# Kernel tuning notes

Measured on AMD Instinct MI355X. Metric: run time of the kernel, lower is better.

Reference implementation:

```python
import numpy as np
import jax, jax.numpy as jnp
from jax import lax

D_MODEL = 2048
BATCH = 4
SEQ = 2048
DEPTH = 1

MEM_LEN = 256
NSA_HEADS = 16
NSA_GROUPS = 4
NSA_REP = NSA_HEADS // NSA_GROUPS
NSA_DK = 128
NSA_DV = 128
CMP_LEN = 32
CMP_STRIDE = 16
CMP_HIDDEN = 1024
SEL_LEN = 64
SEL_TOPK = 16
WIN = 512
WIN_QB = 128
SEL_QB = 32
RET_HEADS = 8
RET_DK = 128
RET_DV = 256
RET_CHUNK = 128
ROPE_BASE = 10000.0
X_HEADS = 4
X_DH = 128
D_FF = 4 * D_MODEL
EPS = 1e-6
NEG = -1e30
NSA_Q = NSA_HEADS * NSA_DK
NSA_KW = NSA_GROUPS * NSA_DK
NSA_VW = NSA_GROUPS * NSA_DV
NSA_GATE = NSA_HEADS * 3
RET_QK = RET_HEADS * RET_DK
RET_V = RET_HEADS * RET_DV
IN_SIZES = (NSA_Q, NSA_KW, NSA_VW, NSA_KW, NSA_VW, NSA_KW, NSA_VW, NSA_GATE,
            RET_QK, RET_QK, RET_V, RET_V, D_MODEL, D_MODEL)
IN_WIDTH = sum(IN_SIZES)


def rmsnorm(x, w):
    xf = x.astype(jnp.float32)
    y = xf * lax.rsqrt(jnp.mean(xf * xf, axis=-1, keepdims=True) + EPS)
    return (y * w.astype(jnp.float32)).astype(x.dtype)


def masked_softmax(s, mask):
    p = jax.nn.softmax(jnp.where(mask, s, NEG), axis=-1)
    return p * mask


def split_in(z):
    offs = np.cumsum(np.array(IN_SIZES))[:-1]
    return jnp.split(z, offs, axis=-1)


def nsa_compress(k, pe, w1, w2):
    B, T, G, d = k.shape
    n_cmp = (T - CMP_LEN) // CMP_STRIDE + 1
    idx = np.arange(n_cmp)[:, None] * CMP_STRIDE + np.arange(CMP_LEN)[None, :]
    blk = k[:, idx] + pe[None, None, :, None, :]
    blk = blk.transpose(0, 1, 3, 2, 4).reshape(B, n_cmp, G, CMP_LEN * d)
    return jax.nn.silu(blk @ w1) @ w2


def cmp_attention(q, kc, vc):
    T, n_cmp = q.shape[1], kc.shape[1]
    s = jnp.einsum('btgrd,bcgd->bgrtc', q, kc).astype(jnp.float32) * (NSA_DK ** -0.5)
    t = jnp.arange(T)
    end = jnp.arange(n_cmp) * CMP_STRIDE + CMP_LEN - 1
    mask = end[None, :] <= t[:, None]
    p = masked_softmax(s, mask)
    o = jnp.einsum('bgrtc,bcgd->btgrd', p.astype(vc.dtype), vc)
    return o, p


def select_blocks(p_cmp, T):
    n_cmp = p_cmp.shape[-1]
    n_sel = T // SEL_LEN
    cs = np.arange(n_cmp) * CMP_STRIDE
    js = np.arange(n_sel) * SEL_LEN
    ov = ((cs[:, None] < js[None, :] + SEL_LEN) & (cs[:, None] + CMP_LEN > js[None, :])).astype(np.float32)
    imp = jnp.einsum('bgrtc,cj->bgtj', p_cmp, jnp.asarray(ov))
    t = jnp.arange(T)
    cur = t // SEL_LEN
    j = jnp.arange(n_sel)
    forced = (j[None, :] == 0) | (j[None, :] == cur[:, None]) | (j[None, :] == cur[:, None] - 1)
    future = j[None, :] > cur[:, None]
    imp = jnp.where(forced, jnp.inf, jnp.where(future, -jnp.inf, imp))
    _, idx = lax.top_k(imp, min(SEL_TOPK, n_sel))
    return idx


def sel_attention(q, ks, vs, idx):
    B, T, G, R, d = q.shape
    dv = vs.shape[-1]
    n_sel = T // SEL_LEN
    n = idx.shape[-1]
    kb = ks.reshape(B, n_sel, SEL_LEN, G, d).transpose(0, 3, 1, 2, 4).reshape(B * G, n_sel, SEL_LEN, d)
    vb = vs.reshape(B, n_sel, SEL_LEN, G, dv).transpose(0, 3, 1, 2, 4).reshape(B * G, n_sel, SEL_LEN, dv)
    nq = T // SEL_QB
    qx = q.reshape(B, nq, SEL_QB, G, R, d).transpose(1, 0, 2, 3, 4, 5)
    ix = idx.reshape(B * G, nq, SEL_QB, n).transpose(1, 0, 2, 3)
    gather = jax.vmap(lambda tab, ii: tab[ii])

    def one(args):
        qb, ib, start = args
        kg = gather(kb, ib).reshape(B, G, SEL_QB, n * SEL_LEN, d)
        vg = gather(vb, ib).reshape(B, G, SEL_QB, n * SEL_LEN, dv)
        s = jnp.einsum('bqgrd,bgqkd->bgrqk', qb, kg).astype(jnp.float32) * (NSA_DK ** -0.5)
        tq = start + jnp.arange(SEL_QB)
        tk = (ib.reshape(B, G, SEL_QB, n)[..., None] * SEL_LEN + jnp.arange(SEL_LEN)).reshape(B, G, SEL_QB, n * SEL_LEN)
        mask = (tk <= tq[None, None, :, None])[:, :, None]
        p = masked_softmax(s, mask)
        return jnp.einsum('bgrqk,bgqkd->bqgrd', p.astype(vg.dtype), vg)

    o = lax.map(one, (qx, ix, jnp.arange(nq) * SEL_QB))
    return o.transpose(1, 0, 2, 3, 4, 5).reshape(B, T, G, R, dv)


def win_attention(q, kw, vw):
    B, T, G, R, d = q.shape
    nb = T // WIN_QB
    P = WIN // WIN_QB

    def band(x):
        xp = jnp.pad(x, ((0, 0), (WIN, 0), (0, 0), (0, 0))).reshape(B, nb + P, WIN_QB, G, x.shape[-1])
        return jnp.concatenate([xp[:, j:j + nb] for j in range(P + 1)], axis=2)

    kb, vb = band(kw), band(vw)
    qb = q.reshape(B, nb, WIN_QB, G, R, d)
    s = jnp.einsum('bnqgrd,bnkgd->bgrnqk', qb, kb).astype(jnp.float32) * (NSA_DK ** -0.5)
    blk = jnp.arange(nb)[:, None] * WIN_QB
    tq = blk + jnp.arange(WIN_QB)[None, :]
    tk = blk - WIN + jnp.arange((P + 1) * WIN_QB)[None, :]
    diff = tq[:, :, None] - tk[:, None, :]
    mask = (diff >= 0) & (diff < WIN) & (tk[:, None, :] >= 0)
    p = masked_softmax(s, mask)
    o = jnp.einsum('bgrnqk,bnkgd->bnqgrd', p.astype(vb.dtype), vb)
    return o.reshape(B, T, G, R, vw.shape[-1])


def rotary(x):
    T, d = x.shape[1], x.shape[-1]
    inv = ROPE_BASE ** (-jnp.arange(0, d, 2, dtype=jnp.float32) / d)
    ang = jnp.arange(T, dtype=jnp.float32)[:, None] * inv[None, :]
    cos, sin = jnp.cos(ang)[None, :, None, :], jnp.sin(ang)[None, :, None, :]
    xf = x.astype(jnp.float32)
    x1, x2 = xf[..., 0::2], xf[..., 1::2]
    return jnp.stack([x1 * cos - x2 * sin, x1 * sin + x2 * cos], axis=-1).reshape(xf.shape)


def retention(q, k, v, gn_w):
    B, T, H, dk = q.shape
    dv = v.shape[-1]
    C = RET_CHUNK
    nc = T // C
    qf = rotary(q)
    kf = rotary(k) * (dk ** -0.5)
    log_g = jnp.log1p(-jnp.exp2(-5.0 - jnp.arange(H, dtype=jnp.float32)))
    i = jnp.arange(C, dtype=jnp.float32)
    rel = i[:, None] - i[None, :]
    decay = jnp.where(rel >= 0, jnp.exp(log_g[:, None, None] * jnp.maximum(rel, 0.0)), 0.0)
    qc = qf.reshape(B, nc, C, H, dk)
    kc = kf.reshape(B, nc, C, H, dk)
    vc = v.astype(jnp.float32).reshape(B, nc, C, H, dv)
    s = jnp.einsum('bnchd,bnmhd->bhncm', qc, kc) * decay[:, None]
    o_intra = jnp.einsum('bhncm,bnmhe->bnche', s, vc)
    w_k = jnp.exp(log_g[:, None] * (C - 1 - i)[None, :])
    kv = jnp.einsum('bnmhd,bnmhe,hm->nbhde', kc, vc, w_k)
    g_chunk = jnp.exp(log_g * C)

    def step(state, kv_n):
        return state * g_chunk[None, :, None, None] + kv_n, state

    _, prev = lax.scan(step, jnp.zeros((B, H, dk, dv), jnp.float32), kv)
    w_q = jnp.exp(log_g[:, None] * (i + 1.0)[None, :])
    o_inter = jnp.einsum('bnchd,nbhde->bnche', qc, prev) * w_q.T[None, None, :, :, None]
    o = (o_intra + o_inter).reshape(B, T, H, dv)
    mu = jnp.mean(o, axis=-1, keepdims=True)
    var = jnp.mean(jnp.square(o - mu), axis=-1, keepdims=True)
    o = ((o - mu) * lax.rsqrt(var + EPS)).reshape(B, T, H * dv) * gn_w.astype(jnp.float32)
    return o.astype(v.dtype)


def hybrid_layer(h, mem, attn_norm_w, w_in, cmp_pe_k, cmp_w1_k, cmp_w2_k, cmp_pe_v, cmp_w1_v, cmp_w2_v,
                 w_a, ret_gn_w, w_b, w_out, x_norm_w, mem_norm_w, wq_x, wk_x, wv_x, wo_x,
                 mlp_norm_w, w_up, w_down):
    B, T, _ = h.shape
    G, R = NSA_GROUPS, NSA_REP
    n = rmsnorm(h, attn_norm_w)
    (q_n, k_c, v_c, k_s, v_s, k_w, v_w, g_nsa,
     q_r, k_r, v_r, g_r, gate_a, gate_b) = split_in(n @ w_in)
    q_n = q_n.reshape(B, T, G, R, NSA_DK)
    kv = lambda a, d: a.reshape(B, T, G, d)
    kc = nsa_compress(kv(k_c, NSA_DK), cmp_pe_k, cmp_w1_k, cmp_w2_k)
    vc = nsa_compress(kv(v_c, NSA_DV), cmp_pe_v, cmp_w1_v, cmp_w2_v)
    o_cmp, p_cmp = cmp_attention(q_n, kc, vc)
    idx = select_blocks(p_cmp, T)
    o_sel = sel_attention(q_n, kv(k_s, NSA_DK), kv(v_s, NSA_DV), idx)
    o_win = win_attention(q_n, kv(k_w, NSA_DK), kv(v_w, NSA_DV))
    g3 = jax.nn.sigmoid(g_nsa).reshape(B, T, G, R, 3)
    o_nsa = (g3[..., 0:1] * o_cmp + g3[..., 1:2] * o_sel + g3[..., 2:3] * o_win).reshape(B, T, NSA_HEADS * NSA_DV)
    o_ret = retention(q_r.reshape(B, T, RET_HEADS, RET_DK), k_r.reshape(B, T, RET_HEADS, RET_DK),
                      v_r.reshape(B, T, RET_HEADS, RET_DV), ret_gn_w)
    o_ret = jax.nn.silu(g_r) * o_ret
    merged = jax.nn.sigmoid(gate_a) * (o_nsa @ w_a) + jax.nn.sigmoid(gate_b) * (o_ret @ w_b)
    h = h + merged @ w_out
    nx = rmsnorm(h, x_norm_w)
    m = rmsnorm(mem, mem_norm_w)
    qx = (nx @ wq_x).reshape(B, T, X_HEADS, X_DH)
    kx = (m @ wk_x).reshape(B, m.shape[1], X_HEADS, X_DH)
    vx = (m @ wv_x).reshape(B, m.shape[1], X_HEADS, X_DH)
    sx = jnp.einsum('bthd,bmhd->bhtm', qx, kx).astype(jnp.float32) * (X_DH ** -0.5)
    px = jax.nn.softmax(sx, axis=-1).astype(vx.dtype)
    ox = jnp.einsum('bhtm,bmhd->bthd', px, vx).reshape(B, T, X_HEADS * X_DH)
    h = h + ox @ wo_x
    nm = rmsnorm(h, mlp_norm_w)
    h = h + jnp.square(jax.nn.relu(nm @ w_up)) @ w_down
    return h


def setup_inputs(seed: int = 0) -> dict:
    key = jax.random.key(seed)
    ks = iter(jax.random.split(key, 32))
    L = DEPTH
    f32 = jnp.float32

    def w(shape, fan_in):
        return jax.random.normal(next(ks), shape, f32) * (fan_in ** -0.5)

    def gain(shape):
        return 1.0 + 0.1 * jax.random.normal(next(ks), shape, f32)

    return {
        "x": jax.random.normal(next(ks), (BATCH, SEQ, D_MODEL), f32),
        "mem": jax.random.normal(next(ks), (BATCH, MEM_LEN, D_MODEL), f32),
        "attn_norm_w": gain((L, D_MODEL)),
        "w_in": w((L, D_MODEL, IN_WIDTH), D_MODEL),
        "cmp_pe_k": 0.02 * jax.random.normal(next(ks), (L, CMP_LEN, NSA_DK), f32),
        "cmp_w1_k": w((L, CMP_LEN * NSA_DK, CMP_HIDDEN), CMP_LEN * NSA_DK),
        "cmp_w2_k": w((L, CMP_HIDDEN, NSA_DK), CMP_HIDDEN),
        "cmp_pe_v": 0.02 * jax.random.normal(next(ks), (L, CMP_LEN, NSA_DV), f32),
        "cmp_w1_v": w((L, CMP_LEN * NSA_DV, CMP_HIDDEN), CMP_LEN * NSA_DV),
        "cmp_w2_v": w((L, CMP_HIDDEN, NSA_DV), CMP_HIDDEN),
        "w_a": w((L, NSA_HEADS * NSA_DV, D_MODEL), NSA_HEADS * NSA_DV),
        "ret_gn_w": gain((L, RET_V)),
        "w_b": w((L, RET_V, D_MODEL), RET_V),
        "w_out": w((L, D_MODEL, D_MODEL), D_MODEL),
        "x_norm_w": gain((L, D_MODEL)),
        "mem_norm_w": gain((L, D_MODEL)),
        "wq_x": w((L, D_MODEL, X_HEADS * X_DH), D_MODEL),
        "wk_x": w((L, D_MODEL, X_HEADS * X_DH), D_MODEL),
        "wv_x": w((L, D_MODEL, X_HEADS * X_DH), D_MODEL),
        "wo_x": w((L, X_HEADS * X_DH, D_MODEL), X_HEADS * X_DH),
# ... rest of the reference not shown
```

## Files before the change

kernel.hip:

```cpp
#include <hip/hip_runtime.h>
#include <hip/hip_cooperative_groups.h>
#include <cstdio>
namespace cg = cooperative_groups;

#ifndef ONE_LAUNCH
#define ONE_LAUNCH 1
#endif

#define DI __device__ __forceinline__
typedef unsigned short bfr;
using bf16x8 = __attribute__((ext_vector_type(8))) short;
using s16x4 = __attribute__((ext_vector_type(4))) short;
using f32x16 = __attribute__((ext_vector_type(16))) float;
using u32x4 = __attribute__((ext_vector_type(4))) unsigned;
#define MFMA(a, b, c) __builtin_amdgcn_mfma_f32_32x32x16_bf16((a), (b), (c), 0, 0, 0)

constexpr int DM = 2048, SEQ = 2048, NTOK = 8192;
constexpr int ZS = 15488;
constexpr int ZC_Q = 0, ZC_KC = 2048, ZC_VC = 2560, ZC_KS = 3072, ZC_VS = 3584, ZC_KW = 4096, ZC_VW = 4608,
              ZC_QR = 5120, ZC_KR = 6144, ZC_VR = 7168, ZC_GR = 9216, ZC_GA = 11264, ZC_GB = 13312, ZC_GN = 15360;
constexpr int NPHASE = 16;

constexpr int ZSP = 15616;
constexpr size_t SZ_WINT = (size_t)ZSP * 2048 * 2;
constexpr size_t SZ_ACT = (size_t)NTOK * 2048 * 2;
constexpr size_t OFF_WINT = 0;
constexpr size_t OFF_N = OFF_WINT + SZ_WINT;
constexpr size_t OFF_MERGED = OFF_WINT;
constexpr size_t OFF_ORET = OFF_N;
constexpr size_t OFF_WUPT = 0;
constexpr size_t OFF_WDOWNT = SZ_ACT;
constexpr size_t OFF_Z = OFF_N + SZ_ACT;
constexpr size_t SZ_Z = (size_t)NTOK * ZS * 2;
constexpr size_t OFF_HID = OFF_Z;
constexpr size_t OFF_H = OFF_Z + (size_t)NTOK * 8192 * 2;
constexpr size_t OFF_NX = OFF_H + (size_t)NTOK * 2048 * 4;
constexpr size_t OFF_QX = OFF_NX + SZ_ACT;
constexpr size_t OFF_OX = OFF_QX + (size_t)NTOK * 512 * 2;
static_assert(OFF_OX + (size_t)NTOK * 512 * 2 <= OFF_Z + SZ_Z, "alias overflow");
constexpr size_t OFF_ZC = OFF_Z + SZ_Z;
constexpr size_t OFF_MN = OFF_ZC + (size_t)NTOK * 2048 * 2;
constexpr size_t OFF_W1T = OFF_MN + (size_t)1024 * 2048 * 2;
constexpr size_t OFF_W2T = OFF_W1T + (size_t)2 * 1024 * 4096 * 2;
constexpr size_t OFF_WAT = OFF_W2T + (size_t)2 * 128 * 1024 * 2;
constexpr size_t OFF_WBT = OFF_WAT + (size_t)2048 * 2048 * 2;
constexpr size_t OFF_WOUTT = OFF_WBT + (size_t)2048 * 2048 * 2;
constexpr size_t OFF_WQT = OFF_WOUTT + (size_t)2048 * 2048 * 2;
constexpr size_t OFF_WKT = OFF_WQT + (size_t)512 * 2048 * 2;
constexpr size_t OFF_WVT = OFF_WKT + (size_t)512 * 2048 * 2;
constexpr size_t OFF_WOT = OFF_WVT + (size_t)512 * 2048 * 2;
constexpr size_t OFF_ROPE = OFF_WOT + (size_t)512 * 2048 * 2;
constexpr size_t OFF_HIDC = OFF_ROPE + (size_t)2048 * 64 * 8;
constexpr size_t OFF_KCVC = OFF_HIDC + (size_t)2 * 2048 * 1024 * 2;
constexpr size_t OFF_SELM = OFF_KCVC + (size_t)2 * 2048 * 128 * 2;
constexpr size_t OFF_ONSA = OFF_SELM + (size_t)16 * 2048 * 4;
constexpr size_t OFF_KX = OFF_ONSA + SZ_ACT;
constexpr size_t OFF_VX = OFF_KX + (size_t)1024 * 512 * 2;
constexpr size_t OFF_RSTAT = OFF_VX + (size_t)1024 * 512 * 2;
constexpr size_t OFF_CTR = OFF_RSTAT + (size_t)NTOK * 8 * 2 * 2 * 4;
constexpr size_t OFF_BAR = OFF_CTR + 256;
constexpr size_t OFF_ROWSS = OFF_BAR + 256;
constexpr size_t WS_END = OFF_ROWSS + (size_t)2 * NTOK * 4;

struct Params {
  const float *x, *mem, *attn_norm_w, *w_in, *pe_k, *w1k, *w2k, *pe_v, *w1v, *w2v, *w_a, *gn_w, *w_b, *w_out, *x_norm_w,
      *mem_norm_w, *wq, *wk, *wv, *wo, *mlp_norm_w, *w_up, *w_down, *final_norm_w;
  float* out;
  char* ws;
  int ph_lo, ph_hi;
  int dbg, pad;
};

constexpr int NTHR = 512;
constexpr int SMEM_BYTES = 131072;
__device__ const float ROPE_INV[64] = {1.0f, 0.865964353f, 0.749894261f, 0.649381638f, 0.562341332f, 0.486967534f, 0.421696514f, 0.365174115f, 0.316227764f, 0.273841977f, 0.237137377f, 0.2053525f, 0.177827939f, 0.153992653f, 0.133352131f, 0.115478203f, 0.100000001f, 0.0865964293f, 0.0749894157f, 0.0649381652f, 0.0562341325f, 0.0486967526f, 0.0421696529f, 0.0365174115f, 0.0316227749f, 0.0273841973f, 0.0237137377f, 0.0205352511f, 0.0177827943f, 0.0153992651f, 0.0133352149f, 0.0115478206f, 0.00999999978f, 0.00865964312f, 0.00749894185f, 0.00649381615f, 0.00562341325f, 0.00486967526f, 0.00421696482f, 0.00365174119f, 0.00316227763f, 0.00273841969f, 0.00237137359f, 0.00205352483f, 0.00177827943f, 0.00153992651f, 0.00133352145f, 0.0011547819f, 0.00100000005f, 0.000865964335f, 0.000749894243f, 0.000649381662f, 0.000562341302f, 0.000486967532f, 0.000421696517f, 0.000365174143f, 0.000316227757f, 0.000273841957f, 0.00023713737f, 0.00020535251f, 0.00017782794f, 0.000153992645f, 0.00013335215f, 0.0001154782f};

DI unsigned pack2(float a, float b) {
  typedef float f2 __attribute__((ext_vector_type(2)));
  typedef __bf16 b2 __attribute__((ext_vector_type(2)));
  f2 v = {a, b};
  b2 r = __builtin_convertvector(v, b2);
  return __builtin_bit_cast(unsigned, r);
}
DI float bflo(unsigned u) { return __uint_as_float(u << 16); }
DI float bfhi(unsigned u) { return __uint_as_float(u & 0xffff0000u); }
DI void st_bf4(bfr* p, float a, float b, float c, float d) {
  uint2 v; v.x = pack2(a, b); v.y = pack2(c, d);
  *(uint2*)p = v;
}
DI float wave_sum(float v) {
#pragma unroll
  for (int o = 32; o > 0; o >>= 1) v += __shfl_xor(v, o);
  return v;
}
DI float sigmoidf_(float x) { return __builtin_amdgcn_rcpf(1.f + __expf(-x)); }
DI int crow(int i, int h) { return (i & 3) + 8 * (i >> 2) + 4 * h; }
DI bf16x8 pack8(const f32x16& x, int s) {
  unsigned a = pack2(x[8 * s], x[8 * s + 1]), b = pack2(x[8 * s + 2], x[8 * s + 3]), c = pack2(x[8 * s + 4], x[8 * s + 5]),
           d = pack2(x[8 * s + 6], x[8 * s + 7]);
  typedef unsigned u4 __attribute__((ext_vector_type(4)));
  u4 v = {a, b, c, d};
  return __builtin_bit_cast(bf16x8, v);
}
DI s16x4 tr_read(const bfr* p) {
  return __builtin_amdgcn_ds_read_tr16_b64_v4i16((__attribute__((address_space(3))) s16x4*)(p));
}

struct TJob { const float* src; bfr* dst; int K, N, ntn, perm; const float* kscale; };
DI TJob get_tjob(const Params& p, int j) {
  TJob t;
  char* ws = p.ws;
  switch (j) {
    case 0: t = {p.w_in, (bfr*)(ws + OFF_WINT), 2048, 15408, 122, 1, nullptr}; break;
    case 1: t = {p.wk, (bfr*)(ws + OFF_WKT), 2048, 512, 4, 0, nullptr}; break;
    case 2: t = {p.wv, (bfr*)(ws + OFF_WVT), 2048, 512, 4, 0, nullptr}; break;
    case 3: t = {p.w1k, (bfr*)(ws + OFF_W1T), 4096, 1024, 8, 0, nullptr}; break;
    case 4: t = {p.w1v, (bfr*)(ws + OFF_W1T) + (size_t)1024 * 4096, 4096, 1024, 8, 0, nullptr}; break;
    case 5: t = {p.w2k, (bfr*)(ws + OFF_W2T), 1024, 128, 1, 0, nullptr}; break;
    case 6: t = {p.w2v, (bfr*)(ws + OFF_W2T) + (size_t)128 * 1024, 1024, 128, 1, 0, nullptr}; break;
    case 7: t = {p.w_a, (bfr*)(ws + OFF_WAT), 2048, 2048, 16, 0, nullptr}; break;
    case 8: t = {p.w_b, (bfr*)(ws + OFF_WBT), 2048, 2048, 16, 0, nullptr}; break;
    case 9: t = {p.w_out, (bfr*)(ws + OFF_WOUTT), 2048, 2048, 16, 0, nullptr}; break;
    case 10: t = {p.wq, (bfr*)(ws + OFF_WQT), 2048, 512, 4, 0, p.x_norm_w}; break;
    case 11: t = {p.wo, (bfr*)(ws + OFF_WOT), 512, 2048, 16, 0, nullptr}; break;
    case 12: t = {p.w_up, (bfr*)(ws + OFF_WUPT), 2048, 8192, 64, 0, p.mlp_norm_w}; break;
    default: t = {p.w_down, (bfr*)(ws + OFF_WDOWNT), 8192, 2048, 16, 0, nullptr}; break;
  }
  return t;
}
DI int tjob_tiles(int j) {
  switch (j) {
    case 0: return 122 * 16;
    case 1: case 2: return 4 * 16;
    case 3: case 4: return 8 * 32;
    case 5: case 6: return 1 * 8;
    case 7: case 8: case 9: return 16 * 16;
    case 10: return 4 * 16;
    case 11: return 16 * 4;
    case 12: return 64 * 16;
    default: return 16 * 64;
  }
}
struct TrRegs { float4 v[8]; };
DI void tr_load(const TJob& t, int tile, TrRegs& rg, const int tid) {
// ... 574 lines not shown
    }
#pragma unroll
    for (int dt = 0; dt < 4; ++dt)
#pragma unroll
      for (int sub = 0; sub < 2; ++sub)
#pragma unroll
        for (int st = 0; st < 2; ++st) {
          const int key0 = 32 * sub + 16 * st + 4 * h;
          const bfr* vp = Vs + (key0 + q4) * VP + 32 * dt + 16 * blk + 4 * p4;
          const s16x4 lo = tr_read(vp);
          const s16x4 hi = tr_read(vp + 8 * VP);
          const bf16x8 vf = __builtin_shufflevector(lo, hi, 0, 1, 2, 3, 4, 5, 6, 7);
          o[dt] = MFMA(vf, pf[sub][st], o[dt]);
        }
    j = jn;
  }

  if (MODE == MODE_SEL && p.dbg) return;
  const size_t mrow = (size_t)(b * SEQ + tq);
  if (MODE == MODE_WIN || MODE == MODE_SEL) {
    const float inv = (l_run > 0.f) ? 1.f / l_run : 0.f;
    const float gate = bflo(z[mrow * ZS + ZC_GN + head * 3 + (MODE == MODE_WIN ? 2 : 1)]);
    bfr* orow = (bfr*)(ws + OFF_ONSA) + mrow * 2048 + head * 128;
    const float sc = inv * gate;
#pragma unroll
    for (int dt = 0; dt < 4; ++dt)
#pragma unroll
      for (int g = 0; g < 4; ++g) {
        bfr* dst = orow + 32 * dt + 8 * g + 4 * h;
        float a = o[dt][4 * g] * sc, bb = o[dt][4 * g + 1] * sc, c = o[dt][4 * g + 2] * sc, d = o[dt][4 * g + 3] * sc;
        if (MODE == MODE_SEL) {
          const uint2 old = *(const uint2*)dst;
          a += bflo(old.x); bb += bfhi(old.x); c += bflo(old.y); d += bfhi(old.y);
        }
        st_bf4(dst, a, bb, c, d);
      }
  } else if (MODE == MODE_X) {
    const float inv = 1.f / l_run;
    bfr* orow = (bfr*)(ws + OFF_OX) + mrow * 512 + head * 128;
#pragma unroll
    for (int dt = 0; dt < 4; ++dt)
#pragma unroll
      for (int g = 0; g < 4; ++g)
        st_bf4(orow + 32 * dt + 8 * g + 4 * h, o[dt][4 * g] * inv, o[dt][4 * g + 1] * inv, o[dt][4 * g + 2] * inv,
               o[dt][4 * g + 3] * inv);
  } else {
    float sm = 0.f, sq = 0.f;
#pragma unroll
    for (int dt = 0; dt < 4; ++dt)
#pragma unroll
      for (int i = 0; i < 16; ++i) { sm += o[dt][i]; sq += o[dt][i] * o[dt][i]; }
    sm += __shfl_xor(sm, 32);
    sq += __shfl_xor(sq, 32);
    if (h == 0) *(float2*)((float*)(ws + OFF_RSTAT) + ((mrow * 8 + head) * 2 + vh) * 2) = make_float2(sm, sq);
    bfr* orow = (bfr*)(ws + OFF_ORET) + mrow * 2048 + head * 256 + vh * 128;
#pragma unroll
    for (int dt = 0; dt < 4; ++dt)
#pragma unroll
      for (int g = 0; g < 4; ++g)
        st_bf4(orow + 32 * dt + 8 * g + 4 * h, o[dt][4 * g], o[dt][4 * g + 1], o[dt][4 * g + 2], o[dt][4 * g + 3]);
  }
}

DI void ret_finish_row(const Params& p, int row, const int t) {
  char* ws = p.ws;
  const bfr* z = (const bfr*)(ws + OFF_Z);
  const int col = t * 8, head = t >> 5;
  const float4 st = *(const float4*)((const float*)(ws + OFF_RSTAT) + ((size_t)row * 8 + head) * 4);
  const float mu = (st.x + st.z) * (1.f / 256.f);
  const float var = fmaxf((st.y + st.w) * (1.f / 256.f) - mu * mu, 0.f);
  const float rstd = rsqrtf(var + 1e-6f);
  bfr* op = (bfr*)(ws + OFF_ORET) + (size_t)row * 2048 + col;
  const u32x4 ov = *(const u32x4*)op;
  const u32x4 gv = *(const u32x4*)(z + (size_t)row * ZS + ZC_GR + col);
  const float4 w0 = *(const float4*)(p.gn_w + col), w1 = *(const float4*)(p.gn_w + col + 4);
  u32x4 res;
  res[0] = pack2((bflo(ov[0]) - mu) * rstd * w0.x * bflo(gv[0]), (bfhi(ov[0]) - mu) * rstd * w0.y * bfhi(gv[0]));
  res[1] = pack2((bflo(ov[1]) - mu) * rstd * w0.z * bflo(gv[1]), (bfhi(ov[1]) - mu) * rstd * w0.w * bfhi(gv[1]));
  res[2] = pack2((bflo(ov[2]) - mu) * rstd * w1.x * bflo(gv[2]), (bfhi(ov[2]) - mu) * rstd * w1.y * bfhi(gv[2]));
  res[3] = pack2((bflo(ov[3]) - mu) * rstd * w1.z * bflo(gv[3]), (bfhi(ov[3]) - mu) * rstd * w1.w * bfhi(gv[3]));
  *(u32x4*)op = res;
}

DI void cmp_item(const Params& p, int item, char* smem, const int tid) {
  bfr* Ks = (bfr*)smem;
  float* impw = (float*)(smem + 128 * KP * 2);
  const int w = tid >> 6, lane = tid & 63, r = lane & 31, h = lane >> 5;
  char* ws = p.ws;
  const bfr* z = (const bfr*)(ws + OFF_Z);
  const int tb = item >> 4, bg = item & 15, b = bg >> 2, grp = bg & 3;
  const int t0 = tb * 64, ti = 32 * (w >> 2) + r, tq = t0 + ti, hw = w & 3, head = grp * 4 + hw;
  const bfr* qrow = z + (size_t)(b * SEQ + tq) * ZS + ZC_Q + head * 128;
  const bfr* kc = (const bfr*)(ws + OFF_KCVC) + (size_t)((b * 4 + grp) * 128) * 128;
  const bfr* vc = kc + (size_t)2048 * 128;
  bf16x8 qf[8];
#pragma unroll
  for (int s = 0; s < 8; ++s) qf[s] = *(const bf16x8*)(qrow + 16 * s + 8 * h);
  u32x4 reg[4];
#pragma unroll
  for (int i = 0; i < 4; ++i) {
    const int c = tid + 512 * i, row = c >> 4, cc = c & 15;
    reg[i] = *(const u32x4*)(kc + row * 128 + cc * 8);
  }
  __syncthreads();
#pragma unroll
  for (int i = 0; i < 4; ++i) {
    const int c = tid + 512 * i, row = c >> 4, cc = c & 15;
    *(u32x4*)(Ks + row * KP + cc * 8) = reg[i];
  }
  __syncthreads();
  f32x16 s[4];
#pragma unroll
  for (int kt = 0; kt < 4; ++kt) {
#pragma unroll
    for (int i = 0; i < 16; ++i) s[kt][i] = 0.f;
#pragma unroll
    for (int ss = 0; ss < 8; ++ss) {
      const bf16x8 kf = *(const bf16x8*)(Ks + (32 * kt + r) * KP + 16 * ss + 8 * h);
      s[kt] = MFMA(kf, qf[ss], s[kt]);
    }
  }
  const float csc = 0.08838834764831845f * 1.4426950408889634f;
  float mx = -INFINITY;
#pragma unroll
  for (int kt = 0; kt < 4; ++kt)
#pragma unroll
    for (int i = 0; i < 16; ++i) {
      const int c = 32 * kt + crow(i, h);
      const bool ok = (c * 16 + 31 <= tq) && (c < 127);
      s[kt][i] = ok ? s[kt][i] * csc : -INFINITY;
      mx = fmaxf(mx, s[kt][i]);
    }
  mx = fmaxf(mx, __shfl_xor(mx, 32));
  const float muse = (mx == -INFINITY) ? 0.f : mx;
  float ls = 0.f;
#pragma unroll
  for (int kt = 0; kt < 4; ++kt)
#pragma unroll
    for (int i = 0; i < 16; ++i) {
      s[kt][i] = __builtin_amdgcn_exp2f(s[kt][i] - muse);
      ls += s[kt][i];
    }
  ls += __shfl_xor(ls, 32);
  const float inv = (ls > 0.f) ? 1.f / ls : 0.f;
#pragma unroll
  for (int kt = 0; kt < 4; ++kt)
#pragma unroll
    for (int i = 0; i < 16; ++i) s[kt][i] *= inv;
  float plast[16];
#pragma unroll
  for (int kt = 0; kt < 4; ++kt)
#pragma unroll
    for (int g = 0; g < 4; ++g) plast[kt * 4 + g] = __shfl_xor(s[kt][4 * g + 3], 32);
#pragma unroll
  for (int kt = 0; kt < 4; ++kt)
#pragma unroll
    for (int g = 0; g < 4; ++g) {
      const int slot = kt * 4 + g;
      const float sum4 = s[kt][4 * g] + s[kt][4 * g + 1] + s[kt][4 * g + 2] + s[kt][4 * g + 3];
      const float prevl = (slot > 0) ? plast[slot > 0 ? slot - 1 : 0] : 0.f;
      const float add = h ? plast[slot] : prevl;
      impw[(hw * 64 + ti) * 32 + 8 * kt + 2 * g + h] = sum4 + add;
    }
  bf16x8 pf[4][2];
#pragma unroll
  for (int kt = 0; kt < 4; ++kt) { pf[kt][0] = pack8(s[kt], 0); pf[kt][1] = pack8(s[kt], 1); }
// ... 143 lines not shown
              const float sc = (n0 >= ZC_KR) ? 0.08838834764831845f : 1.f;
              epi8_foreach(acc, m0, n0, wr, wc, fr, fq, [&](int m, int n, const f32x4& v0, const f32x4& v1) {
                const int t = m & 2047, i0 = (n & 127) >> 1;
                const float* rp = rope + (size_t)(t * 64 + i0) * 2;
                const f32x4 c01 = *(const f32x4*)rp, c23 = *(const f32x4*)(rp + 4);
                f32x4 a0, a1;
                a0[0] = (v0[0] * c01[0] - v0[1] * c01[1]) * sc; a0[1] = (v0[0] * c01[1] + v0[1] * c01[0]) * sc;
                a0[2] = (v0[2] * c01[2] - v0[3] * c01[3]) * sc; a0[3] = (v0[2] * c01[3] + v0[3] * c01[2]) * sc;
                a1[0] = (v1[0] * c23[0] - v1[1] * c23[1]) * sc; a1[1] = (v1[0] * c23[1] + v1[1] * c23[0]) * sc;
                a1[2] = (v1[2] * c23[2] - v1[3] * c23[3]) * sc; a1[3] = (v1[2] * c23[3] + v1[3] * c23[2]) * sc;
                st_bf8(z + (size_t)m * ZS + n, a0, a1);
              });
            } else if (n0 < ZC_GA) {
              epi8_foreach(acc, m0, n0, wr, wc, fr, fq, [&](int m, int n, const f32x4& v0, const f32x4& v1) {
                f32x4 a0, a1;
#pragma unroll
                for (int j = 0; j < 4; ++j) { a0[j] = v0[j] * sigmoidf_(v0[j]); a1[j] = v1[j] * sigmoidf_(v1[j]); }
                st_bf8(z + (size_t)m * ZS + n, a0, a1);
              });
            } else {
              epi8_foreach(acc, m0, n0, wr, wc, fr, fq, [&](int m, int n, const f32x4& v0, const f32x4& v1) {
                if (n >= ZS) return;
                f32x4 a0, a1;
#pragma unroll
                for (int j = 0; j < 4; ++j) { a0[j] = sigmoidf_(v0[j]); a1[j] = sigmoidf_(v1[j]); }
                st_bf8(z + (size_t)m * ZS + n, a0, a1);
              });
            }
          });
      }
      {
        const int nunits = 32 * 61;
        const int nlong = (nunits % G == 0) ? 0 : nunits % G;
        const int nshort = G - nlong;
        const int sb_ = bid - nlong;
        if (sb_ >= 0) {
          for (int u = sb_; u < 32; u += nshort) {
            f32x16 acc[1][4];
            acc_zero<1>(acc);
            const int which = u >> 4, mt = (u & 15) >> 2, nt = u & 3;
            const int m0 = mt * 256, n0 = nt * 128;
            PlainPtr af{(const bfr*)(ws + OFF_MN) + (size_t)m0 * 2048, 2048};
            PlainPtr bf{(const bfr*)(ws + (which ? OFF_WVT : OFF_WKT)) + (size_t)n0 * 2048, 2048};
            gemm_main<1>(acc, af, bf, 32, smem, tid);
            bfr* dstb = (bfr*)(ws + (which ? OFF_VX : OFF_KX));
            gemm_epi<1>(acc, m0, n0, tid, [&](int m, int n, float a, float b, float c, float d) { st_bf4(dstb + (size_t)m * 512 + n, a, b, c, d); });
          }
          int tot2 = 0;
          for (int j = 3; j < 12; ++j) tot2 += tjob_tiles(j);
          tr_run(p, 3, sb_, nshort, tot2, (float*)smem, tid);
        }
      }
    } break;
    case 2: {
      for (int it = grab(ctr + 0, slot, tid); it < 64; it = grab(ctr + 0, slot, tid)) {
        const int which = it >> 5, mt = (it & 31) >> 2, nt = it & 3;
        const int m0 = mt * 256, n0 = nt * 256;
        f32x16 acc[2][4];
        acc_zero<2>(acc);
        struct GatherA {
          const bfr* base; int m0;
          DI int rowoff(int row) const {
            const int R = m0 + row;
            const int bb = R >> 9, g = (R >> 7) & 3;
            int c = R & 127; c = c > 126 ? 126 : c;
            return (bb * SEQ + c * 16) * 2048 + g * 128;
          }
          DI int koff(int kk) const { const int l = kk >> 7; return l * 2048 + ((l >> 4) << 10) + (kk & 127); }
        };
        GatherA af{(const bfr*)(ws + OFF_ZC) + which * 512, m0};
        PlainPtr bf{(const bfr*)(ws + OFF_W1T) + (size_t)which * 1024 * 4096 + (size_t)n0 * 4096, 4096};
        gemm_main<2>(acc, af, bf, 64, smem, tid);
        bfr* hid = (bfr*)(ws + OFF_HIDC) + (size_t)which * 2048 * 1024;
        gemm_epi<2>(acc, m0, n0, tid, [&](int m, int n, float a, float b, float c, float d) {
          st_bf4(hid + (size_t)m * 1024 + n, a * sigmoidf_(a), b * sigmoidf_(b), c * sigmoidf_(c), d * sigmoidf_(d));
        });
      }
      for (int it = grab(ctr + 1, slot, tid); it < 1024; it = grab(ctr + 1, slot, tid)) {
        if (it < 512) attn_item<MODE_RET>(p, it, smem, tid);
        else attn_item<MODE_WIN>(p, it - 512, smem, tid);
      }
    } break;
    case 3: {
      for (int it = bid; it < 16 + NTOK / 2; it += G) {
        if (it >= 16) { ret_finish_row(p, (it - 16) * 2 + (tid >> 8), tid & 255); continue; }
        const int which = it >> 3, mt = it & 7;
        const int m0 = mt * 256;
        f32x16 acc[1][4];
        acc_zero<1>(acc);
        PlainPtr af{(const bfr*)(ws + OFF_HIDC) + (size_t)which * 2048 * 1024 + (size_t)m0 * 1024, 1024};
        PlainPtr bf{(const bfr*)(ws + OFF_W2T) + (size_t)which * 128 * 1024, 1024};
        gemm_main<1>(acc, af, bf, 16, smem, tid);
        bfr* dstb = (bfr*)(ws + OFF_KCVC) + (size_t)which * 2048 * 128;
        gemm_epi<1>(acc, m0, 0, tid, [&](int m, int n, float a, float b, float c, float d) { st_bf4(dstb + (size_t)m * 128 + n, a, b, c, d); });
      }
    } break;
    case 4: {
      for (int it = bid; it < 512; it += G) cmp_item(p, it, smem, tid);
    } break;
    case 5: {
      for (int it = grab(ctr + 2, slot, tid); it < 512; it = grab(ctr + 2, slot, tid)) attn_item<MODE_SEL>(p, it, smem, tid);
    } break;
    case 6: {
      bfr* mg = (bfr*)(ws + OFF_MERGED);
      gemm8_phase(smem, (const bfr*)(ws + OFF_ONSA), (const bfr*)(ws + OFF_WAT), 2048, 32 * 8, G, bid, tid,
        [&](const f32x4 (&acc)[2][2][4][2], int m0, int n0, int wr, int wc, int fr, int fq) {
          epi8_foreach(acc, m0, n0, wr, wc, fr, fq, [&](int m, int n, const f32x4& v0, const f32x4& v1) {
            const u32x4 ga = *(const u32x4*)(z + (size_t)m * ZS + ZC_GA + n);
            f32x4 a0 = {bflo(ga[0]) * v0[0], bfhi(ga[0]) * v0[1], bflo(ga[1]) * v0[2], bfhi(ga[1]) * v0[3]};
            f32x4 a1 = {bflo(ga[2]) * v1[0], bfhi(ga[2]) * v1[1], bflo(ga[3]) * v1[2], bfhi(ga[3]) * v1[3]};
            st_bf8(mg + (size_t)m * 2048 + n, a0, a1);
          });
        });
      gemm8_phase(smem, (const bfr*)(ws + OFF_ORET), (const bfr*)(ws + OFF_WBT), 2048, 32 * 8, G, bid, tid,
        [&](const f32x4 (&acc)[2][2][4][2], int m0, int n0, int wr, int wc, int fr, int fq) {
          epi8_foreach(acc, m0, n0, wr, wc, fr, fq, [&](int m, int n, const f32x4& v0, const f32x4& v1) {
            const u32x4 gb = *(const u32x4*)(z + (size_t)m * ZS + ZC_GB + n);
            bfr* dst = mg + (size_t)m * 2048 + n;
            const u32x4 old = *(const u32x4*)dst;
            f32x4 a0 = {bflo(old[0]) + bflo(gb[0]) * v0[0], bfhi(old[0]) + bfhi(gb[0]) * v0[1], bflo(old[1]) + bflo(gb[1]) * v0[2], bfhi(old[1]) + bfhi(gb[1]) * v0[3]};
            f32x4 a1 = {bflo(old[2]) + bflo(gb[2]) * v1[0], bfhi(old[2]) + bfhi(gb[2]) * v1[1], bflo(old[3]) + bflo(gb[3]) * v1[2], bfhi(old[3]) + bfhi(gb[3]) * v1[3]};
            st_bf8(dst, a0, a1);
          });
        });
    } break;
    case 7: {
      gemm8_phase(smem, (const bfr*)(ws + OFF_MERGED), (const bfr*)(ws + OFF_WOUTT), 2048, 32 * 8, G, bid, tid,
        [&](const f32x4 (&acc)[2][2][4][2], int m0, int n0, int wr, int wc, int fr, int fq) {
          epi8_resid(acc, m0, n0, wr, wc, fr, fq, p.x, (float*)(ws + OFF_H), (bfr*)(ws + OFF_NX), (float*)(ws + OFF_ROWSS));
        });
    } break;
    case 8: case 12: break;
    case 9: {
      const int ng = (G > 128) ? 128 : G;
      if (bid < ng)
      for (int v = bid; v < 32 * 4; v += ng) {
        int mt, nt;
        map_tile32(v, mt, nt);
        const int m0 = mt * 256, n0 = nt * 128;
        f32x16 acc[1][4];
        acc_zero<1>(acc);
        PlainPtr af{(const bfr*)(ws + OFF_NX) + (size_t)m0 * 2048, 2048};
        PlainPtr bf{(const bfr*)(ws + OFF_WQT) + (size_t)n0 * 2048, 2048};
        gemm_main<1>(acc, af, bf, 32, smem, tid);
        bfr* qx = (bfr*)(ws + OFF_QX);
        const float* rss = (const float*)(ws + OFF_ROWSS);
        gemm_epi<1>(acc, m0, n0, tid, [&](int m, int n, float a, float b, float c, float d) {
          const float rs = rsqrtf(rss[m] * (1.f / 2048.f) + 1e-6f);
          st_bf4(qx + (size_t)m * 512 + n, a * rs, b * rs, c * rs, d * rs);
        });
      }
      {
        const int nt12 = tjob_tiles(12);
        for (int c = grab(ctr + 3, slot, tid); c * 8 < nt12; c = grab(ctr + 3, slot, tid))
          tr_run(p, 12, c * 8, 1, (c * 8 + 8 < nt12) ? c * 8 + 8 : nt12, (float*)smem, tid);
      }
    } break;
    case 10: {
      const int ng = (G > 128) ? 128 : G;
      if (bid < ng)
        for (int it = bid; it < 128; it += ng) attn_item<MODE_X>(p, it, smem, tid);
      {
        const int nt13 = tjob_tiles(13);
        for (int c = grab(ctr + 4, slot, tid); c * 8 < nt13; c = grab(ctr + 4, slot, tid))
          tr_run(p, 13, c * 8, 1, (c * 8 + 8 < nt13) ? c * 8 + 8 : nt13, (float*)smem, tid);
      }
    } break;
    case 11: {
      gemm8_phase(smem, (const bfr*)(ws + OFF_OX), (const bfr*)(ws + OFF_WOT), 512, 32 * 8, G, bid, tid,
        [&](const f32x4 (&acc)[2][2][4][2], int m0, int n0, int wr, int wc, int fr, int fq) {
          epi8_resid(acc, m0, n0, wr, wc, fr, fq, (const float*)(ws + OFF_H), (float*)(ws + OFF_H), (bfr*)(ws + OFF_NX), (float*)(ws + OFF_ROWSS) + NTOK);
        });
    } break;
    case 13: {
      bfr* hid = (bfr*)(ws + OFF_HID);
      const float* rss = (const float*)(ws + OFF_ROWSS) + NTOK;
      gemm8_phase(smem, (const bfr*)(ws + OFF_NX), (const bfr*)(ws + OFF_WUPT), 2048, 32 * 32, G, bid, tid,
        [&](const f32x4 (&acc)[2][2][4][2], int m0, int n0, int wr, int wc, int fr, int fq) {
          epi8_foreach(acc, m0, n0, wr, wc, fr, fq, [&](int m, int n, const f32x4& v0, const f32x4& v1) {
            const float rs = rsqrtf(rss[m] * (1.f / 2048.f) + 1e-6f);
            f32x4 a0, a1;
#pragma unroll
            for (int j = 0; j < 4; ++j) { const float t0 = fmaxf(v0[j], 0.f) * rs, t1 = fmaxf(v1[j], 0.f) * rs; a0[j] = t0 * t0; a1[j] = t1 * t1; }
            st_bf8(hid + (size_t)m * 8192 + n, a0, a1);
          });
        });
    } break;
    case 14: {
      const float* hbuf = (const float*)(ws + OFF_H);
      gemm8_phase(smem, (const bfr*)(ws + OFF_HID), (const bfr*)(ws + OFF_WDOWNT), 8192, 32 * 8, G, bid, tid,
        [&](const f32x4 (&acc)[2][2][4][2], int m0, int n0, int wr, int wc, int fr, int fq) {
          epi8_foreach(acc, m0, n0, wr, wc, fr, fq, [&](int m, int n, const f32x4& v0, const f32x4& v1) {
            const float* sp = hbuf + (size_t)m * 2048 + n;
            const f32x4 x0 = *(const f32x4*)sp, x1 = *(const f32x4*)(sp + 4);
            float* dp = p.out + (size_t)m * 2048 + n;
            *(f32x4*)dp = x0 + v0; *(f32x4*)(dp + 4) = x1 + v1;
          });
        });
    } break;
    case 15: {
      for (int it = bid; it < 1024; it += G) {
        const int row = it * 8 + (tid >> 6);
        rmsnorm_row(p.out + (size_t)row * 2048, p.final_norm_w, nullptr, p.out + (size_t)row * 2048, tid);
      }
    } break;
    default: break;
  }
}

DI void fast_grid_barrier(unsigned* ctr, const unsigned target) {
  asm volatile("s_waitcnt vmcnt(0)" ::: "memory");
  __syncthreads();
  if (threadIdx.x == 0) {
    __builtin_amdgcn_fence(__ATOMIC_RELEASE, "agent");
    asm volatile("s_waitcnt vmcnt(0)" ::: "memory");
    __hip_atomic_fetch_add(ctr, 1u, __ATOMIC_RELAXED, __HIP_MEMORY_SCOPE_AGENT);
    unsigned sp = 0;
    while (__hip_atomic_load(ctr, __ATOMIC_RELAXED, __HIP_MEMORY_SCOPE_AGENT) < target) {
      __builtin_amdgcn_s_sleep(1);
      if (++sp > (1u << 22)) break;
    }
    __builtin_amdgcn_fence(__ATOMIC_ACQUIRE, "agent");
    asm volatile("s_waitcnt vmcnt(0)" ::: "memory");
  }
  __syncthreads();
}

__global__ void __launch_bounds__(512, 2) mega(Params p) {
  extern __shared__ __attribute__((aligned(1024))) char smem[];
  __shared__ int slot;
  cg::grid_group grid = cg::this_grid();
  const int wave_s = __builtin_amdgcn_readfirstlane((int)(threadIdx.x >> 6));
  unsigned nbar = 0;
  for (int ph = p.ph_lo; ph < p.ph_hi; ++ph) {
    if (ph == 8 || ph == 12) continue;
    run_phase(p, ph, smem, &slot, wave_s, 0);
#ifdef PROBE_PH
    if (ph == PROBE_PH)
      for (int rep = 1; rep <= PROBE_N; ++rep) { grid.sync(); run_phase(p, ph, smem, &slot, wave_s, rep); }
#endif
    if (ph + 1 < p.ph_hi) {
      if (p.dbg == 12345) grid.sync();
      ++nbar; fast_grid_barrier((unsigned*)(p.ws + OFF_BAR), nbar * gridDim.x);
    }
  }
}

extern "C" void kernel_launch(void* const* d_in, const int* in_sizes, int n_in, void* d_out, int out_size, void* d_ws,
                              size_t ws_size, hipStream_t stream) {
  static int grid_blocks = 0;
  if (!grid_blocks) {
    int dev = 0, cus = 0, per_cu = 0;
    (void)hipGetDevice(&dev);
    (void)hipDeviceGetAttribute(&cus, hipDeviceAttributeMultiprocessorCount, dev);
    (void)hipFuncSetAttribute((const void*)mega, hipFuncAttributeMaxDynamicSharedMemorySize, SMEM_BYTES);
    (void)hipOccupancyMaxActiveBlocksPerMultiprocessor(&per_cu, mega, NTHR, SMEM_BYTES);
    if (per_cu < 1) per_cu = 1;
    if (per_cu > 1) per_cu = 1;
    grid_blocks = cus * per_cu;
    grid_blocks &= ~7;
    if (ws_size < WS_END || n_in != 24) { fprintf(stderr, "kernel_launch: ws %zu < %zu or n_in %d\n", ws_size, (size_t)WS_END, n_in); grid_blocks = -1; }
  }
  if (grid_blocks < 0) return;
  Params p{};
  const float** pp = (const float**)&p;
  for (int i = 0; i < 24; ++i) pp[i] = (const float*)d_in[i];
  p.out = (float*)d_out;
  p.ws = (char*)d_ws;
#if ONE_LAUNCH
  p.ph_lo = 0; p.ph_hi = NPHASE;
  (void)hipMemsetAsync((char*)d_ws + OFF_BAR, 0, 256, stream);
  void* args[] = {&p};
  hipError_t e = hipLaunchCooperativeKernel((void*)mega, dim3(grid_blocks), dim3(NTHR), args, SMEM_BYTES, stream);
  if (e != hipSuccess) fprintf(stderr, "cooperative launch failed: %s (grid %d)\n", hipGetErrorString(e), grid_blocks);
#else
  for (int ph = 0; ph < NPHASE; ++ph) {
    p.ph_lo = ph; p.ph_hi = ph + 1;
    hipLaunchKernelGGL(mega, dim3(grid_blocks), dim3(NTHR), SMEM_BYTES, stream, p);
  }
#endif
}
```

Before: 2.121 ms.

## Use hierarchical per-XCD grid barrier and batch retention finish rows

Replaces the single-counter grid barrier with a two-level barrier: blocks first sync on a per-XCD counter, then one leader per XCD syncs on a top-level counter and releases its local group through a per-XCD generation word. This cuts contention on one global atomic across all CUs at each of the phase barriers. Separately, the retention group-norm finish step now handles 4 rows per thread with loads issued up front, which gives fewer loop iterations and more memory-level parallelism. The barrier adds an XCD-id register read, a startup census of blocks per XCD, and more complex timeout logic, with some risk of correctness issues if the census races.

```diff
diff --git a/kernel.hip b/kernel.hip
--- a/kernel.hip
+++ b/kernel.hip
@@ -59,7 +59,8 @@
 constexpr size_t OFF_RSTAT = OFF_VX + (size_t)1024 * 512 * 2;
 constexpr size_t OFF_CTR = OFF_RSTAT + (size_t)NTOK * 8 * 2 * 2 * 4;
 constexpr size_t OFF_BAR = OFF_CTR + 256;
-constexpr size_t OFF_ROWSS = OFF_BAR + 256;
+constexpr size_t BAR_BYTES = 16384;
+constexpr size_t OFF_ROWSS = OFF_BAR + BAR_BYTES;
 constexpr size_t WS_END = OFF_ROWSS + (size_t)2 * NTOK * 4;
 
 struct Params {
@@ -800,6 +801,34 @@
   *(u32x4*)op = res;
 }
 
+DI void ret_finish_rows4(const Params& p, int row0, const int t) {
+  char* ws = p.ws;
+  const bfr* z = (const bfr*)(ws + OFF_Z);
+  const int col = t * 8, head = t >> 5;
+  float4 st[4];
+  u32x4 ov[4], gv[4];
+#pragma unroll
+  for (int q = 0; q < 4; ++q) {
+    const size_t row = (size_t)(row0 + 2 * q);
+    st[q] = *(const float4*)((const float*)(ws + OFF_RSTAT) + (row * 8 + head) * 4);
+    ov[q] = *(const u32x4*)((const bfr*)(ws + OFF_ORET) + row * 2048 + col);
+    gv[q] = *(const u32x4*)(z + row * ZS + ZC_GR + col);
+  }
+  const float4 w0 = *(const float4*)(p.gn_w + col), w1 = *(const float4*)(p.gn_w + col + 4);
+#pragma unroll
+  for (int q = 0; q < 4; ++q) {
+    const float mu = (st[q].x + st[q].z) * (1.f / 256.f);
+    const float var = fmaxf((st[q].y + st[q].w) * (1.f / 256.f) - mu * mu, 0.f);
+    const float rstd = rsqrtf(var + 1e-6f);
+    u32x4 res;
+    res[0] = pack2((bflo(ov[q][0]) - mu) * rstd * w0.x * bflo(gv[q][0]), (bfhi(ov[q][0]) - mu) * rstd * w0.y * bfhi(gv[q][0]));
+    res[1] = pack2((bflo(ov[q][1]) - mu) * rstd * w0.z * bflo(gv[q][1]), (bfhi(ov[q][1]) - mu) * rstd * w0.w * bfhi(gv[q][1]));
+    res[2] = pack2((bflo(ov[q][2]) - mu) * rstd * w1.x * bflo(gv[q][2]), (bfhi(ov[q][2]) - mu) * rstd * w1.y * bfhi(gv[q][2]));
+    res[3] = pack2((bflo(ov[q][3]) - mu) * rstd * w1.z * bflo(gv[q][3]), (bfhi(ov[q][3]) - mu) * rstd * w1.w * bfhi(gv[q][3]));
+    *(u32x4*)((bfr*)(ws + OFF_ORET) + (size_t)(row0 + 2 * q) * 2048 + col) = res;
+  }
+}
+
 DI void cmp_item(const Params& p, int item, char* smem, const int tid) {
   bfr* Ks = (bfr*)smem;
   float* impw = (float*)(smem + 128 * KP * 2);
@@ -1109,8 +1138,8 @@
       }
     } break;
     case 3: {
-      for (int it = bid; it < 16 + NTOK / 2; it += G) {
-        if (it >= 16) { ret_finish_row(p, (it - 16) * 2 + (tid >> 8), tid & 255); continue; }
+      for (int it = bid; it < 16 + NTOK / 8; it += G) {
+        if (it >= 16) { ret_finish_rows4(p, (it - 16) * 8 + (tid >> 8), tid & 255); continue; }
         const int which = it >> 3, mt = it & 7;
         const int m0 = mt * 256;
         f32x16 acc[1][4];
@@ -1235,20 +1264,62 @@
   }
 }
 
-DI void fast_grid_barrier(unsigned* ctr, const unsigned target) {
+#define XB_TMO      128
+#define XB_XCNT(j)  (256  + 64 * (j))
+#define XB_XSUB(j)  (1280 + 64 * (j))
+#define XB_XGEN(j)  (2304 + 64 * (j))
+#define XB_TOP      3328
+#define XB_TOPGEN   3392
+#define XB_SPIN_CAP (1u << 18)
+DI unsigned xb_ld(unsigned* p) { return __hip_atomic_load(p, __ATOMIC_RELAXED, __HIP_MEMORY_SCOPE_AGENT); }
+DI unsigned xb_add(unsigned* p, unsigned v) { return __hip_atomic_fetch_add(p, v, __ATOMIC_RELAXED, __HIP_MEMORY_SCOPE_AGENT); }
+DI unsigned xb_xcc_id() { return (unsigned)__builtin_amdgcn_s_getreg((3 << 11) | 20) & 0xFu; }
+#define XB_SPIN(cond, bar) do { unsigned _sp = 0; while (cond) { __builtin_amdgcn_s_sleep(1); \
+    if ((++_sp & 255u) == 0u) { if (xb_ld(&(bar)[XB_TMO])) break; if (_sp > XB_SPIN_CAP) { atomicAdd(&(bar)[XB_TMO], 1u); break; } } } } while (0)
+struct XcdBarrier { unsigned* bar; unsigned x; volatile unsigned* st; };
+DI XcdBarrier xcd_barrier_post(unsigned* bar, volatile unsigned* st) {
+  XcdBarrier b; b.bar = bar; b.x = xb_xcc_id(); b.st = st;
+  if (threadIdx.x == 0) (void)xb_add(&bar[XB_XCNT(b.x)], 1u);
+  return b;
+}
+DI void xcd_barrier_complete(unsigned* bar, unsigned x, unsigned& nloc, unsigned& nx) {
+  const unsigned Gt = gridDim.x * gridDim.y * gridDim.z;
+  unsigned sum, cnt, mine, sp = 0u;
+  for (;;) {
+    sum = 0u; cnt = 0u; mine = 0u;
+#pragma unroll
+    for (unsigned j = 0; j < 16; ++j) { const unsigned c = xb_ld(&bar[XB_XCNT(j)]); sum += c; cnt += (c > 0u) ? 1u : 0u; mine = (j == x) ? c : mine; }
+    if (sum == Gt) break;
+    __builtin_amdgcn_s_sleep(1);
+    if ((++sp & 255u) == 0u) { if (xb_ld(&bar[XB_TMO])) break; if (sp > XB_SPIN_CAP) { atomicAdd(&bar[XB_TMO], 1u); break; } }
+  }
+  nloc = mine > 0u ? mine : 1u; nx = cnt > 0u ? cnt : 1u;
+}
+DI void xcd_barrier(const XcdBarrier& b) {
   asm volatile("s_waitcnt vmcnt(0)" ::: "memory");
   __syncthreads();
   if (threadIdx.x == 0) {
-    __builtin_amdgcn_fence(__ATOMIC_RELEASE, "agent");
-    asm volatile("s_waitcnt vmcnt(0)" ::: "memory");
-    __hip_atomic_fetch_add(ctr, 1u, __ATOMIC_RELAXED, __HIP_MEMORY_SCOPE_AGENT);
-    unsigned sp = 0;
-    while (__hip_atomic_load(ctr, __ATOMIC_RELAXED, __HIP_MEMORY_SCOPE_AGENT) < target) {
-      __builtin_amdgcn_s_sleep(1);
-      if (++sp > (1u << 22)) break;
-    }
-    __builtin_amdgcn_fence(__ATOMIC_ACQUIRE, "agent");
-    asm volatile("s_waitcnt vmcnt(0)" ::: "memory");
+    unsigned* bar = b.bar;
+    __builtin_amdgcn_s_waitcnt(0);
+    unsigned nloc = b.st[0], nx = b.st[1];
+    if (nloc == 0u) { xcd_barrier_complete(bar, b.x, nloc, nx); b.st[0] = nloc; b.st[1] = nx; }
+    const unsigned old = xb_add(&bar[XB_XSUB(b.x)], 1u);
+    const unsigned gen = old / nloc;
+    if (old + 1u == (gen + 1u) * nloc) {
+      __builtin_amdgcn_fence(__ATOMIC_RELEASE, "agent");
+      asm volatile("s_waitcnt vmcnt(0)" ::: "memory");
+      const unsigned og = xb_add(&bar[XB_TOP], 1u);
+      const unsigned tg = og / nx;
+      if (og + 1u == (tg + 1u) * nx) xb_add(&bar[XB_TOPGEN], 1u);
+      else XB_SPIN(xb_ld(&bar[XB_TOPGEN]) == tg, bar);
+      __builtin_amdgcn_fence(__ATOMIC_ACQUIRE, "agent");
+      xb_add(&bar[XB_XGEN(b.x)], 1u);
+      asm volatile("s_waitcnt vmcnt(0)" ::: "memory");
+    } else {
+      XB_SPIN(xb_ld(&bar[XB_XGEN(b.x)]) == gen, bar);
+      __builtin_amdgcn_fence(__ATOMIC_ACQUIRE, "agent");
+      asm volatile("s_waitcnt vmcnt(0)" ::: "memory");
+    }
   }
   __syncthreads();
 }
@@ -1256,19 +1327,22 @@
 __global__ void __launch_bounds__(512, 2) mega(Params p) {
   extern __shared__ __attribute__((aligned(1024))) char smem[];
   __shared__ int slot;
+  __shared__ unsigned xb_st[4];
   cg::grid_group grid = cg::this_grid();
   const int wave_s = __builtin_amdgcn_readfirstlane((int)(threadIdx.x >> 6));
-  unsigned nbar = 0;
+  if (threadIdx.x < 4) xb_st[threadIdx.x] = 0u;
+  __syncthreads();
+  const XcdBarrier xb = xcd_barrier_post((unsigned*)(p.ws + OFF_BAR), xb_st);
   for (int ph = p.ph_lo; ph < p.ph_hi; ++ph) {
     if (ph == 8 || ph == 12) continue;
     run_phase(p, ph, smem, &slot, wave_s, 0);
 #ifdef PROBE_PH
     if (ph == PROBE_PH)
-      for (int rep = 1; rep <= PROBE_N; ++rep) { grid.sync(); run_phase(p, ph, smem, &slot, wave_s, rep); }
+      for (int rep = 1; rep <= PROBE_N; ++rep) { xcd_barrier(xb); run_phase(p, ph, smem, &slot, wave_s, rep); }
 #endif
     if (ph + 1 < p.ph_hi) {
       if (p.dbg == 12345) grid.sync();
-      ++nbar; fast_grid_barrier((unsigned*)(p.ws + OFF_BAR), nbar * gridDim.x);
+      xcd_barrier(xb);
     }
   }
 }
@@ -1296,7 +1370,7 @@
   p.ws = (char*)d_ws;
 #if ONE_LAUNCH
   p.ph_lo = 0; p.ph_hi = NPHASE;
-  (void)hipMemsetAsync((char*)d_ws + OFF_BAR, 0, 256, stream);
+  (void)hipMemsetAsync((char*)d_ws + OFF_BAR, 0, BAR_BYTES, stream);
   void* args[] = {&p};
   hipError_t e = hipLaunchCooperativeKernel((void*)mega, dim3(grid_blocks), dim3(NTHR), args, SMEM_BYTES, stream);
   if (e != hipSuccess) fprintf(stderr, "cooperative launch failed: %s (grid %d)\n", hipGetErrorString(e), grid_blocks);
```

After: 1.941 ms. 1.09x faster.
